# Kernel optimization log

Hardware: AMD Instinct MI355X
Metric: run time of the kernel (lower is better)

## Reference

```python
import math
import jax
import jax.numpy as jnp
from jax import lax
import numpy as np

D_MODEL = 1024
BATCH = 4
SEQ = 8192
DEPTH = 2

D_MIX = D_MODEL
GROUP_W = D_MIX // 4
HEAD_DIM = 64
GLA_HEADS = GROUP_W // HEAD_DIM
GLA_GATE_RANK = 16
GLA_GATE_NORMALIZER = 16.0
GLA_CHUNK = 64
FOX_HEADS = GROUP_W // HEAD_DIM
FOX_BLOCK = 128
SSM_HEADS = GROUP_W // HEAD_DIM
SSM_HEAD_DIM = HEAD_DIM
SSM_GROUPS = 2
SSM_STATE = 128
SSM_CONV = 4
SSM_CHUNK = 128
SSM_XBC = GROUP_W + 2 * SSM_GROUPS * SSM_STATE
SC_GROUPS = 4
SC_CONV = 3
D_FF = 2816
EPS = 1e-6

GLA_COLS = 4 * GROUP_W + GLA_GATE_RANK
FOX_COLS = 3 * GROUP_W + FOX_HEADS
SSM_COLS = GROUP_W + SSM_XBC + SSM_HEADS
SC_COLS = 3 * GROUP_W
IN_COLS = GLA_COLS + FOX_COLS + SSM_COLS + SC_COLS


def rms_norm(x, g):
    xf = x.astype(jnp.float32)
    y = xf * lax.rsqrt(jnp.mean(xf * xf, axis=-1, keepdims=True) + EPS)
    return (y * g.astype(jnp.float32)).astype(x.dtype)


def headwise_rms(x, g, n):
    shp = x.shape
    y = rms_norm(x.reshape(shp[:-1] + (shp[-1] // n, n)), g.reshape(-1, n))
    return y.reshape(shp)


def swiglu(h, w_gate, w_up, w_down):
    return (jax.nn.silu(h @ w_gate) * (h @ w_up)) @ w_down


def causal_depthwise_conv(u, w):
    K, C = w.shape
    return lax.conv_general_dilated(
        u, w[:, None, :].astype(u.dtype), window_strides=(1,),
        padding=[(K - 1, 0)], dimension_numbers=('NWC', 'WIO', 'NWC'),
        feature_group_count=C)


def gla_mixer(q, k, v, g_out, g_lr, w_gate_up, b_gate, norm_g):
    dtype = q.dtype
    f32 = jnp.float32
    Bsz, L, _ = q.shape
    H, D, C = GLA_HEADS, HEAD_DIM, GLA_CHUNK
    NC = L // C
    log_a = jax.nn.log_sigmoid((g_lr @ w_gate_up + b_gate).astype(f32)) / GLA_GATE_NORMALIZER

    def chunked(t):
        return t.astype(f32).reshape(Bsz, NC, C, H, D)

    qc = chunked(q) * (D ** -0.5)
    kc, vc, gc = chunked(k), chunked(v), chunked(log_a)
    b = jnp.cumsum(gc, axis=2)
    b_last = b[:, :, -1]
    q_dec = qc * jnp.exp(b)
    k_dec = kc * jnp.exp(-b)
    causal = jnp.tril(jnp.ones((C, C), bool))
    att = jnp.einsum('bnihd,bnjhd->bnhij', q_dec, k_dec)
    att = jnp.where(causal, att, 0.0)
    o_intra = jnp.einsum('bnhij,bnjhv->bnihv', att, vc)
    k_to_end = kc * jnp.exp(b_last[:, :, None] - b)
    chunk_kv = jnp.einsum('bnjhd,bnjhv->nbhdv', k_to_end, vc)
    chunk_decay = jnp.exp(b_last).transpose(1, 0, 2, 3)

    def step(S, inp):
        kv, dec = inp
        return S * dec[..., None] + kv, S

    S0 = jnp.zeros((Bsz, H, D, D), f32)
    _, S_prev = lax.scan(step, S0, (chunk_kv, chunk_decay))
    o_inter = jnp.einsum('bnihd,nbhdv->bnihv', q_dec, S_prev)
    o = (o_intra + o_inter).reshape(Bsz, L, H * D)
    o = headwise_rms(o, norm_g, D) * jax.nn.silu(g_out.astype(f32))
    return o.astype(dtype)


def fox_mixer(q, k, v, f_logit, b_forget, q_norm, k_norm, out_norm):
    dtype = q.dtype
    f32 = jnp.float32
    Bsz, L, _ = q.shape
    H, D, T = FOX_HEADS, HEAD_DIM, FOX_BLOCK
    NB = L // T
    qh = rms_norm(q.astype(f32).reshape(Bsz, L, H, D), q_norm) * (D ** -0.5)
    kh = rms_norm(k.astype(f32).reshape(Bsz, L, H, D), k_norm)
    vh = v.astype(f32).reshape(Bsz, L, H, D)
    log_f = jax.nn.log_sigmoid(f_logit.astype(f32) + b_forget.astype(f32))
    F = jnp.cumsum(log_f, axis=1)
    q_blocks = qh.reshape(Bsz, NB, T, H, D).transpose(1, 0, 2, 3, 4)
    F_blocks = F.reshape(Bsz, NB, T, H).transpose(1, 0, 2, 3)
    F_keys = F.transpose(0, 2, 1)[:, :, None, :]
    k_pos = jnp.arange(L)

    def block(args):
        qb, Fb, i = args
        s = jnp.einsum('bqhd,bkhd->bhqk', qb, kh)
        s = s + (Fb.transpose(0, 2, 1)[..., None] - F_keys)
        q_pos = i * T + jnp.arange(T)
        s = jnp.where(k_pos[None, :] <= q_pos[:, None], s, -jnp.inf)
        p = jax.nn.softmax(s, axis=-1)
        return jnp.einsum('bhqk,bkhd->bqhd', p, vh)

    o = lax.map(block, (q_blocks, F_blocks, jnp.arange(NB)))
    o = o.transpose(1, 0, 2, 3, 4).reshape(Bsz, L, H * D)
    return headwise_rms(o, out_norm, D).astype(dtype)


def ssd_mixer(z, xbc, dt_raw, conv_w, conv_b, dt_bias, A_log, D_skip, norm_g):
    dtype = z.dtype
    f32 = jnp.float32
    Bsz, L, _ = z.shape
    H, P, G, N, Q = SSM_HEADS, SSM_HEAD_DIM, SSM_GROUPS, SSM_STATE, SSM_CHUNK
    NC = L // Q
    xbc = jax.nn.silu(causal_depthwise_conv(xbc, conv_w) + conv_b).astype(f32)
    xs = xbc[..., :GROUP_W].reshape(Bsz, L, H, P)
    Bm = jnp.repeat(xbc[..., GROUP_W:GROUP_W + G * N].reshape(Bsz, L, G, N), H // G, axis=2)
    Cm = jnp.repeat(xbc[..., GROUP_W + G * N:].reshape(Bsz, L, G, N), H // G, axis=2)
    dt = jax.nn.softplus(dt_raw.astype(f32) + dt_bias.astype(f32))
    A = -jnp.exp(A_log.astype(f32))
    a = (dt * A).reshape(Bsz, NC, Q, H).transpose(0, 3, 1, 2)
    Xd = (xs * dt[..., None]).reshape(Bsz, NC, Q, H, P)
    Bc = Bm.reshape(Bsz, NC, Q, H, N)
    Cc = Cm.reshape(Bsz, NC, Q, H, N)
    a_cs = jnp.cumsum(a, axis=-1)
    causal = jnp.tril(jnp.ones((Q, Q), bool))
    seg = a_cs[..., :, None] - a_cs[..., None, :]
    Lmat = jnp.exp(jnp.where(causal, seg, -jnp.inf))
    scores = jnp.einsum('bcihn,bcjhn->bhcij', Cc, Bc) * Lmat
    y_diag = jnp.einsum('bhcij,bcjhp->bcihp', scores, Xd)
    decay_to_end = jnp.exp(a_cs[..., -1:] - a_cs)
    chunk_states = jnp.einsum('bcjhn,bhcj,bcjhp->cbhpn', Bc, decay_to_end, Xd)
    chunk_decay = jnp.exp(a_cs[..., -1]).transpose(2, 0, 1)

    def step(S, inp):
        st, dec = inp
        return S * dec[..., None, None] + st, S

    S0 = jnp.zeros((Bsz, H, P, N), f32)
    _, S_prev = lax.scan(step, S0, (chunk_states, chunk_decay))
    y_off = jnp.einsum('bcihn,cbhpn,bhci->bcihp', Cc, S_prev, jnp.exp(a_cs))
    y = (y_diag + y_off).reshape(Bsz, L, H, P) + xs * D_skip.astype(f32)[:, None]
    y = y.reshape(Bsz, L, H * P) * jax.nn.silu(z.astype(f32))
    return headwise_rms(y, norm_g, GROUP_W // G).astype(dtype)


def short_conv_mixer(b_gate, c_gate, val, conv_w, out_norm):
    y = b_gate * causal_depthwise_conv(c_gate * val, conv_w)
    return headwise_rms(y, out_norm, GROUP_W // SC_GROUPS)


def hybrid_mixing(h, w_in, gla_w_gate_up, gla_b_gate, gla_norm,
                  fox_b_forget, fox_q_norm, fox_k_norm, fox_out_norm,
                  ssm_conv_w, ssm_conv_b, ssm_dt_bias, ssm_A_log, ssm_D, ssm_norm,
                  sc_conv_w, sc_out_norm, w_out):
    proj = h @ w_in
    sizes = ([GROUP_W] * 4 + [GLA_GATE_RANK] + [GROUP_W] * 3 + [FOX_HEADS]
             + [GROUP_W, SSM_XBC, SSM_HEADS] + [GROUP_W] * 3)
    cuts = [int(c) for c in np.cumsum(sizes)[:-1]]
    (a_q, a_k, a_v, a_g, a_lr, b_q, b_k, b_v, b_f,
     c_z, c_xbc, c_dt, d_b, d_c, d_v) = jnp.split(proj, cuts, axis=-1)
    y_a = gla_mixer(a_q, a_k, a_v, a_g, a_lr, gla_w_gate_up, gla_b_gate, gla_norm)
    y_b = fox_mixer(b_q, b_k, b_v, b_f, fox_b_forget, fox_q_norm, fox_k_norm, fox_out_norm)
    y_c = ssd_mixer(c_z, c_xbc, c_dt, ssm_conv_w, ssm_conv_b, ssm_dt_bias, ssm_A_log, ssm_D, ssm_norm)
    y_d = short_conv_mixer(d_b, d_c, d_v, sc_conv_w, sc_out_norm)
    y = jnp.concatenate([y_a, y_b, y_c, y_d], axis=-1).astype(h.dtype)
    return y @ w_out


def setup_inputs(seed: int = 0) -> dict:
    key = jax.random.key(seed)
    k = jax.random.split(key, 27)
    f32 = jnp.float32
    Ld = DEPTH

    def nrm(kk, shape, scale):
        return jax.random.normal(kk, shape, f32) * scale

    def gain(kk, shape):
        return 1.0 + 0.02 * jax.random.normal(kk, shape, f32)

    dt0 = jnp.exp(jax.random.uniform(k[16], (Ld, SSM_HEADS), f32, math.log(1e-3), math.log(1e-1)))
    return {
        'x': nrm(k[0], (BATCH, SEQ, D_MODEL), 1.0),
        'ffn1_norm': gain(k[1], (Ld, D_MODEL)),
        'ffn1_w_gate': nrm(k[2], (Ld, D_MODEL, D_FF), D_MODEL ** -0.5),
        'ffn1_w_up': nrm(k[3], (Ld, D_MODEL, D_FF), D_MODEL ** -0.5),
        'ffn1_w_down': nrm(k[4], (Ld, D_FF, D_MODEL), D_FF ** -0.5),
        'mix_norm': gain(k[5], (Ld, D_MODEL)),
        'w_in': nrm(k[6], (Ld, D_MODEL, IN_COLS), D_MODEL ** -0.5),
        'gla_w_gate_up': nrm(k[7], (Ld, GLA_GATE_RANK, GROUP_W), GLA_GATE_RANK ** -0.5),
        'gla_b_gate': nrm(k[8], (Ld, GROUP_W), 0.1),
        'gla_norm': gain(k[9], (Ld, GROUP_W)),
        'fox_b_forget': 2.0 + nrm(k[10], (Ld, FOX_HEADS), 0.1),
        'fox_q_norm': gain(k[11], (Ld, HEAD_DIM)),
        'fox_k_norm': gain(k[12], (Ld, HEAD_DIM)),
        'fox_out_norm': gain(k[13], (Ld, GROUP_W)),
        'ssm_conv_w': nrm(k[14], (Ld, SSM_CONV, SSM_XBC), SSM_CONV ** -0.5),
        'ssm_conv_b': nrm(k[15], (Ld, SSM_XBC), 0.02),
        'ssm_dt_bias': dt0 + jnp.log(-jnp.expm1(-dt0)),
        'ssm_A_log': jnp.log(jax.random.uniform(k[17], (Ld, SSM_HEADS), f32, 1.0, 16.0)),
        'ssm_D': 1.0 + nrm(k[18], (Ld, SSM_HEADS), 0.1),
        'ssm_norm': gain(k[19], (Ld, GROUP_W)),
        'sc_conv_w': nrm(k[20], (Ld, SC_CONV, GROUP_W), SC_CONV ** -0.5),
        'sc_out_norm': gain(k[21], (Ld, GROUP_W)),
        'w_out': nrm(k[22], (Ld, D_MIX, D_MODEL), D_MIX ** -0.5),
        'ffn2_norm': gain(k[23], (Ld, D_MODEL)),
        'ffn2_w_gate': nrm(k[24], (Ld, D_MODEL, D_FF), D_MODEL ** -0.5),
        'ffn2_w_up': nrm(k[25], (Ld, D_MODEL, D_FF), D_MODEL ** -0.5),
        'ffn2_w_down': nrm(k[26], (Ld, D_FF, D_MODEL), D_FF ** -0.5),
    }


def reference(x, ffn1_norm, ffn1_w_gate, ffn1_w_up, ffn1_w_down,
              mix_norm, w_in, gla_w_gate_up, gla_b_gate, gla_norm,
              fox_b_forget, fox_q_norm, fox_k_norm, fox_out_norm,
              ssm_conv_w, ssm_conv_b, ssm_dt_bias, ssm_A_log, ssm_D, ssm_norm,
              sc_conv_w, sc_out_norm, w_out,
              ffn2_norm, ffn2_w_gate, ffn2_w_up, ffn2_w_down):
    for l in range(DEPTH):
        x = x + 0.5 * swiglu(rms_norm(x, ffn1_norm[l]), ffn1_w_gate[l], ffn1_w_up[l], ffn1_w_down[l])
        h = rms_norm(x, mix_norm[l])
        x = x + hybrid_mixing(h, w_in[l], gla_w_gate_up[l], gla_b_gate[l], gla_norm[l],
                              fox_b_forget[l], fox_q_norm[l], fox_k_norm[l], fox_out_norm[l],
                              ssm_conv_w[l], ssm_conv_b[l], ssm_dt_bias[l], ssm_A_log[l],
                              ssm_D[l], ssm_norm[l], sc_conv_w[l], sc_out_norm[l], w_out[l])
        x = x + 0.5 * swiglu(rms_norm(x, ffn2_norm[l]), ffn2_w_gate[l], ffn2_w_up[l], ffn2_w_down[l])
    return x
```

## Files before the change

### kernel.hip

```cpp
#include <hip/hip_runtime.h>
#include <hip/hip_cooperative_groups.h>
#include <cstdio>
#include <cstdint>
namespace cg = cooperative_groups;
namespace pg8 {
#define PG8_LAS __attribute__((address_space(3)))
typedef unsigned short bf16_t;
typedef short bf16x8 __attribute__((ext_vector_type(8)));
typedef float f32x4 __attribute__((ext_vector_type(4)));
typedef unsigned u32x4 __attribute__((ext_vector_type(4)));
constexpr int BM = 256, BK = 64, HALF = 128, HTB = HALF * BK * 2  , STAGE_BYTES = 8 * HTB, NXCD = 8, WGM = 8;

__host__ __device__ __forceinline__ int lds_byte(int r, int c) { const int st = (r >> 4) * 2 + (c >> 5), rr = r & 15, cc = c & 31, ob = rr * 64 + cc * 2; return st * 1024 + (ob ^ (((ob >> 9) & 1) << 5)); }
__host__ __device__ __forceinline__ void stage_rc(int b, int& R, int& C) { const int st = b / 1024, sb = b % 1024, swz = sb ^ (((sb >> 9) & 1) << 5); R = (st >> 1) * 16 + swz / 64; C = (st & 1) * 32 + (swz % 64) / 2; }
__host__ __device__ __forceinline__ int perm32(int rho) { const int n = rho >> 4, i = rho & 15; return 8 * (i >> 2) + 4 * n + (i & 3); }

struct Unit { int pm, pn; };
struct Gemm { const bf16_t* A; const bf16_t* Bt; int M, N, K; };

struct StaticOrder {
    int nM, nN, nwg, G, c;
    __host__ __device__ void init(int M, int N, int G_, int c_) { nM = M / BM; nN = N / BM; nwg = nM * nN; G = G_; c = c_; }
    __host__ __device__ bool next(int i, Unit& u) const {
        const long L = (long)i * G + c; if (L >= nwg) return false;
// ... 463 lines not shown
#pragma unroll
    for (int vt = 0; vt < 2; ++vt)
#pragma unroll
        for (int g = 0; g < 4; ++g) { u32x2 w; w.x = pk2(o[vt][4 * g], o[vt][4 * g + 1]); w.y = pk2(o[vt][4 * g + 2], o[vt][4 * g + 3]);
            lds_st<u32x2>(st, r32 * STG_ROW + (32 * vt + 8 * g + 4 * hi) * 2, w); }
}
__device__ __forceinline__ void load8f(const float* p, float (&o)[8]) { const f32x4 a = *(const f32x4*)p, b = *(const f32x4*)(p + 4); o[0] = a.x; o[1] = a.y; o[2] = a.z; o[3] = a.w; o[4] = b.x; o[5] = b.y; o[6] = b.z; o[7] = b.w; }
__device__ __forceinline__ bf16x8 ldg_f32_as_bf16x8(const float* p) { const f32x4 a = *(const f32x4*)p, b = *(const f32x4*)(p + 4); return pack8(a.x, a.y, a.z, a.w, b.x, b.y, b.z, b.w); }
__device__ __forceinline__ u32x4 pack8u(const float (&v)[8]) { u32x4 w; w.x = pk2(v[0], v[1]); w.y = pk2(v[2], v[3]); w.z = pk2(v[4], v[5]); w.w = pk2(v[6], v[7]); return w; }


__device__ __forceinline__ void small_gates_unit(const Ctx& C0, const bf16* Xb, const bf16* Wt, const unsigned long long* rs, bf16* P, int unit) {
    const Ctx C = relaunder(C0);
    typedef float f32x4v __attribute__((ext_vector_type(4)));
    const int r16 = C.lane & 15, kq = C.lane >> 4, m0 = 16 * unit;
    const bf16* ap = Wt + (size_t)(NPG + r16) * D + 8 * kq; const bf16* bp = Xb + (size_t)(m0 + r16) * D + 8 * kq;
    f32x4v acc0 = (f32x4v){0.f, 0.f, 0.f, 0.f}, acc1 = acc0;
#pragma unroll 1
    for (int half = 0; half < 2; ++half) {
        bf16x8 a0[16], a1[16], bb[16];
#pragma unroll
        for (int s = 0; s < 16; ++s) { const int ko = 32 * (16 * half + s); a0[s] = *(const bf16x8*)(ap + ko); a1[s] = *(const bf16x8*)(ap + (size_t)16 * D + ko); bb[s] = *(const bf16x8*)(bp + ko); }
#pragma unroll
        for (int s = 0; s < 16; ++s) { acc0 = __builtin_amdgcn_mfma_f32_16x16x32_bf16(a0[s], bb[s], acc0, 0, 0, 0); acc1 = __builtin_amdgcn_mfma_f32_16x16x32_bf16(a1[s], bb[s], acc1, 0, 0, 0); }
    }
    const float rstd = rsqrtf((float)rs[m0 + r16] * (1.0f / 1048576.0f) * (1.0f / 1024.0f) + EPS);
    bf16* o = P + (size_t)(m0 + r16) * NP + NPG + 4 * kq;
    { u32x2 w; w.x = pk2(acc0[0] * rstd, acc0[1] * rstd); w.y = pk2(acc0[2] * rstd, acc0[3] * rstd); *(u32x2*)o = w; }
    if (kq < 2) { u32x2 w; w.x = pk2(acc1[0] * rstd, acc1[1] * rstd); w.y = pk2(acc1[2] * rstd, acc1[3] * rstd); *(u32x2*)(o + 16) = w; }
}
__device__ __forceinline__ f32x4 sc_cv(const bf16* P, int m, int c) {
    const u32x2 a = *(const u32x2*)(P + (size_t)m * NP + PC_DC + c), b = *(const u32x2*)(P + (size_t)m * NP + PC_DV + c);
    return (f32x4){lo16(a.x) * lo16(b.x), hi16(a.x) * hi16(b.x), lo16(a.y) * lo16(b.y), hi16(a.y) * hi16(b.y)};
}
__device__ __forceinline__ void sc_unit(const Ctx& C0, const bf16* P, bf16* Y, const float* cw, const float* gn, int wu) {
    const Ctx C = relaunder(C0);
    const int c = 4 * C.lane, m0 = 32 * wu, t0 = m0 & (L - 1);
    const f32x4 w0 = *(const f32x4*)(cw + c), w1 = *(const f32x4*)(cw + 256 + c), w2 = *(const f32x4*)(cw + 512 + c), g = *(const f32x4*)(gn + c);
    f32x4 p2 = (f32x4){0.f, 0.f, 0.f, 0.f}, p1 = p2;
    if (t0 > 0) { p2 = sc_cv(P, m0 - 2, c); p1 = sc_cv(P, m0 - 1, c); }
    for (int i = 0; i < 32; ++i) {
        const int m = m0 + i; const f32x4 cv = sc_cv(P, m, c);
        const u32x2 bb = *(const u32x2*)(P + (size_t)m * NP + PC_DB + c);
        const f32x4 bg = (f32x4){lo16(bb.x), hi16(bb.x), lo16(bb.y), hi16(bb.y)};
        const f32x4 y = bg * (w0 * p2 + w1 * p1 + w2 * cv);
        float ss = (y.x * y.x + y.y * y.y) + (y.z * y.z + y.w * y.w);
        ss += __shfl_xor(ss, 1); ss += __shfl_xor(ss, 2); ss += __shfl_xor(ss, 4); ss += __shfl_xor(ss, 8);
        const float rstd = rsqrtf(ss * (1.f / 64.f) + EPS);
        u32x2 w; w.x = pk2(y.x * rstd * g.x, y.y * rstd * g.y); w.y = pk2(y.z * rstd * g.z, y.w * rstd * g.w);
        *(u32x2*)(Y + (size_t)m * D + 768 + c) = w;
        p2 = p1; p1 = cv;
    }
}
__device__ __forceinline__ void foxprep_unit(const Ctx& C0, const bf16* P, bf16* Vt, float* Fraw, const float* bfor, int wu) {
    const Ctx C = relaunder(C0);
    const int lane = C.lane, c = 4 * lane, h = lane >> 4, d = c & 63, m0 = 32 * wu, b = m0 / L, t0 = m0 & (L - 1);
    for (int i8 = 0; i8 < 4; ++i8) {
        u32x2 vraw[8];
#pragma unroll
        for (int j = 0; j < 8; ++j) vraw[j] = *(const u32x2*)(P + (size_t)(m0 + 8 * i8 + j) * NP + PC_BV + c);
        bf16* vrow = Vt + ((size_t)((b * 4 + h) * 64 + d)) * L + t0 + 8 * i8;
        u32x4 e0, e1, e2, e3;
#define FP_LO(a, b) (((a) & 0xffffu) | ((b) << 16))
#define FP_HI(a, b) (((a) >> 16) | ((b) & 0xffff0000u))
        e0.x = FP_LO(vraw[0].x, vraw[1].x); e0.y = FP_LO(vraw[2].x, vraw[3].x); e0.z = FP_LO(vraw[4].x, vraw[5].x); e0.w = FP_LO(vraw[6].x, vraw[7].x);
        e1.x = FP_HI(vraw[0].x, vraw[1].x); e1.y = FP_HI(vraw[2].x, vraw[3].x); e1.z = FP_HI(vraw[4].x, vraw[5].x); e1.w = FP_HI(vraw[6].x, vraw[7].x);
        e2.x = FP_LO(vraw[0].y, vraw[1].y); e2.y = FP_LO(vraw[2].y, vraw[3].y); e2.z = FP_LO(vraw[4].y, vraw[5].y); e2.w = FP_LO(vraw[6].y, vraw[7].y);
        e3.x = FP_HI(vraw[0].y, vraw[1].y); e3.y = FP_HI(vraw[2].y, vraw[3].y); e3.z = FP_HI(vraw[4].y, vraw[5].y); e3.w = FP_HI(vraw[6].y, vraw[7].y);
#undef FP_LO
#undef FP_HI
        *(u32x4*)(vrow) = e0; *(u32x4*)(vrow + L) = e1; *(u32x4*)(vrow + 2 * L) = e2; *(u32x4*)(vrow + 3 * L) = e3;
        if (lane < 32) { const int j = lane >> 2, hh = lane & 3; const int m = m0 + 8 * i8 + j;
            const float f = bf2f(P[(size_t)m * NP + PC_BF + hh]) + bfor[hh];
            Fraw[(size_t)(b * 4 + hh) * L + t0 + 8 * i8 + j] = logsigmoid(f); }
    }
}

constexpr int G_QD = 0, G_KD = 33792, G_VT = 67584, G_GLR = 104448, G_TOT = 108544, G_STG = 110592;
constexpr int GROW = 528, TROW = 144;
__device__ __forceinline__ float gla_la(ldsp GLR, int t, const float (&w2)[16], float bg) {
    float z = bg;
#pragma unroll
    for (int r4 = 0; r4 < 4; ++r4) { const f32x4 gl = lds_ld<f32x4>(GLR, (t * 16 + r4 * 4) * 4); z += gl.x * w2[4 * r4] + gl.y * w2[4 * r4 + 1] + gl.z * w2[4 * r4 + 2] + gl.w * w2[4 * r4 + 3]; }
    const float ls = fminf(z, 0.f) - __logf(1.0f + __expf(-fabsf(z)));
    return ls * (1.f / 16.f);
}
__device__ __forceinline__ void gla_gate(const Ctx& C, ldsp GLR, ldsp TOT, const bf16* P, const float* w2g, const float* bgate, int m0, int c, int th, float (&bb)[32], float& blast) {
    for (int e = C.tid; e < 1024; e += NTHREADS) { const int t = e >> 4, r = e & 15; lds_st<float>(GLR, e * 4, bf2f(P[(size_t)(m0 + t) * NP + PC_ALR + r])); }
    float w2[16];
#pragma unroll
    for (int r = 0; r < 16; ++r) w2[r] = w2g[r * 256 + c];
    const float bg = bgate[c];
    __syncthreads();
    float run = 0.f;
#pragma unroll
    for (int i = 0; i < 32; ++i) { run += gla_la(GLR, 32 * th + i, w2, bg); bb[i] = run; if (i & 1) __builtin_amdgcn_sched_barrier(0); }
    lds_st<float>(TOT, (th * 256 + c) * 4, run);
    __syncthreads();
    const float t0 = lds_ld<float>(TOT, c * 4), t1 = lds_ld<float>(TOT, (256 + c) * 4);
    if (th) {
#pragma unroll
        for (int i = 0; i < 32; ++i) bb[i] += t0;
    }
    blast = t0 + t1;
}
__device__ __forceinline__ void gla_passA(const Ctx& C0, const bf16* P, float* GST, float* GD, const float* w2g, const float* bgate, int unit) {
    const Ctx C = relaunder(C0);
    const int b = unit >> 7, n = unit & 127, m0 = b * L + 64 * n, c = C.tid & 255, th = C.tid >> 8;
    __syncthreads();
    const ldsp QD = lds_opaque(C.lds + G_QD), KD = lds_opaque(C.lds + G_KD), VT_ = lds_opaque(C.lds + G_VT), GLR = lds_opaque(C.lds + G_GLR), TOT = lds_opaque(C.lds + G_TOT);
    bf16 rk[32], rv[32];
#pragma unroll
    for (int i = 0; i < 32; ++i) { const size_t ro = (size_t)(m0 + 32 * th + i) * NP; rk[i] = P[ro + PC_AK + c]; rv[i] = P[ro + PC_AV + c]; }
// ... 178 lines not shown
    __syncthreads();
    const int w = C.wave, hh = w >> 2, it = w & 3, r32 = C.lane & 31, hi = C.lane >> 5, h = 2 * g + hh;
    const float acs_i = lds_ld<float>(SM, (S_ACS - S_AS) + (hh * 128 + 32 * it + r32) * 4);
    f32x16 o[2]; o[0] = (f32x16){}; o[1] = (f32x16){};
    u32x4 xpre[4], zpre[4];
#pragma unroll
    for (int q4 = 0; q4 < 4; ++q4) { const int m_ = m0 + 32 * it + 8 * q4 + (C.lane >> 3); const int ch_ = 8 * (C.lane & 7);
        xpre[q4] = *(const u32x4*)(XS + (size_t)m_ * 256 + g * 128 + hh * 64 + ch_); zpre[q4] = *(const u32x4*)(P + (size_t)m_ * NP + PC_CZ + g * 128 + hh * 64 + ch_); }
#pragma unroll
    for (int s = 0; s < 8; ++s) { const bf16x8 cf = lds_ld<bf16x8>(SC, (32 * it + r32) * SROW + (16 * s + 8 * hi) * 2);
#pragma unroll
        for (int pt = 0; pt < 2; ++pt) o[pt] = MFMA32(sfr[pt][s], cf, o[pt]); }
    { const float ei = __expf(acs_i);
#pragma unroll
      for (int r = 0; r < 16; ++r) { o[0][r] *= ei; o[1][r] *= ei; } }
    for (int jt = 0; jt <= it; ++jt) {
        f32x16 X = (f32x16){};
#pragma unroll
        for (int s = 0; s < 8; ++s) { const bf16x8 bf = lds_ld<bf16x8>(SB, (32 * jt + r32) * SROW + (16 * s + 8 * hi) * 2);
            const bf16x8 cf = lds_ld<bf16x8>(SC, (32 * it + r32) * SROW + (16 * s + 8 * hi) * 2); X = MFMA32(bf, cf, X); }
#pragma unroll
        for (int r = 0; r < 16; ++r) { const int jl = 32 * jt + crow(r, hi); const float aj = lds_ld<float>(SM, (S_ACS - S_AS) + (hh * 128 + jl) * 4);
            X[r] = (jl <= 32 * it + r32) ? X[r] * __expf(acs_i - aj) : 0.f; }
#pragma unroll
        for (int s2 = 0; s2 < 2; ++s2) { const bf16x8 pf = pack8(X[8 * s2], X[8 * s2 + 1], X[8 * s2 + 2], X[8 * s2 + 3], X[8 * s2 + 4], X[8 * s2 + 5], X[8 * s2 + 6], X[8 * s2 + 7]);
#pragma unroll
            for (int pt = 0; pt < 2; ++pt) { const int ao = (hh * 64 + 32 * pt + r32) * SROW + (32 * jt + 16 * s2 + 4 * hi) * 2;
                const bf16x8 af = cat2(lds_ld<u32x2>(SX, ao), lds_ld<u32x2>(SX, ao + 16)); o[pt] = MFMA32(af, pf, o[pt]); } }
    }
    ldsp stg = C.lds + S_STG + w * STG_BYTES;
    stage_write(stg, o, r32, hi);
    asm volatile("s_waitcnt lgkmcnt(0)" ::: "memory");
    float yy[4][8]; const float Dh = Dsk[h]; const int ch = 8 * (C.lane & 7);
#pragma unroll
    for (int q4 = 0; q4 < 4; ++q4) { const int row = 8 * q4 + (C.lane >> 3); const int m = m0 + 32 * it + row;
        float xs[8], z[8]; unpack8(lds_ld<u32x4>(stg, row * STG_ROW + ch * 2), yy[q4]); unpack8(xpre[q4], xs); unpack8(zpre[q4], z);
        float ss = 0.f;
#pragma unroll
        for (int e = 0; e < 8; ++e) { yy[q4][e] = (yy[q4][e] + xs[e] * Dh) * silu(z[e]); ss += yy[q4][e] * yy[q4][e]; }
        ss += __shfl_xor(ss, 1); ss += __shfl_xor(ss, 2); ss += __shfl_xor(ss, 4);
        if ((C.lane & 7) == 0) lds_st<float>(SM, (S_SSX - S_AS) + ((hh * 4 + it) * 32 + row) * 4, ss); }
    __syncthreads();
    float gn[8]; load8f(gnorm + g * 128 + hh * 64 + ch, gn);
#pragma unroll
    for (int q4 = 0; q4 < 4; ++q4) { const int row = 8 * q4 + (C.lane >> 3); const int m = m0 + 32 * it + row;
        const float ss = lds_ld<float>(SM, (S_SSX - S_AS) + ((0 * 4 + it) * 32 + row) * 4) + lds_ld<float>(SM, (S_SSX - S_AS) + ((1 * 4 + it) * 32 + row) * 4);
        const float rstd = rsqrtf(ss * (1.f / 128.f) + EPS);
#pragma unroll
        for (int e = 0; e < 8; ++e) yy[q4][e] = yy[q4][e] * rstd * gn[e];
        *(u32x4*)(Y + (size_t)m * D + 512 + g * 128 + hh * 64 + ch) = pack8u(yy[q4]); }
}

constexpr int F_FS = 0, F_BUF = 32768, F_KROW = 144, F_VROW = 400, F_KB = 192 * F_KROW, F_BUFB = F_KB + 64 * F_VROW, F_STG = F_BUF, F_FLAG = F_BUF + 2 * F_BUFB;
__device__ __forceinline__ u32x4 fox_knorm(u32x4 raw, const float (&g)[8]) {
    float v[8]; unpack8(raw, v); float ss = 0.f;
#pragma unroll
    for (int e = 0; e < 8; ++e) ss += v[e] * v[e];
    ss += __shfl_xor(ss, 1); ss += __shfl_xor(ss, 2); ss += __shfl_xor(ss, 4);
    const float r = rsqrtf(ss * (1.f / 64.f) + EPS);
#pragma unroll
    for (int e = 0; e < 8; ++e) v[e] = v[e] * r * g[e];
    return pack8u(v);
}
__device__ __forceinline__ void fox_attn_unit(const Ctx& C0, const bf16* P, const bf16* Vt, const float* Fl, bf16* Y, const float* qn, const float* kn, const float* on, int unit) {
    const Ctx C = relaunder(C0);
    const int bh = unit >> 5, qb = unit & 31, b = bh >> 2, h = bh & 3, q0 = qb * 256, nk = q0 + 256, w = C.wave, r32 = C.lane & 31, hi = C.lane >> 5;
    __syncthreads();
    const float* Flg = Fl + (size_t)bh * L;
    { f32x4 fv[4];
#pragma unroll
      for (int k = 0; k < 4; ++k) { const int i = 4 * C.tid + 4 * NTHREADS * k; if (i < nk) fv[k] = *(const f32x4*)(Flg + i); }
#pragma unroll
      for (int k = 0; k < 4; ++k) { const int i = 4 * C.tid + 4 * NTHREADS * k; if (i < nk) lds_st<f32x4>(C.lds, F_FS + i * 4, fv[k]); } }
    float gm = fabsf(qn[C.lane]), km = fabsf(kn[C.lane]);
#pragma unroll
    for (int o_ = 1; o_ < 64; o_ <<= 1) { gm = fmaxf(gm, __shfl_xor(gm, o_)); km = fmaxf(km, __shfl_xor(km, o_)); }
    __syncthreads();
    const int q0w = q0 + 32 * w, ktlast = (q0w + 31) >> 6, ktlast_b = 4 * qb + 3;
    const float TH = 16.f * LOG2E * gm * km + 64.f;
    int lo, lo_b;
    { const float Fq0 = lds_ld<float>(C.lds, F_FS + q0w * 4); int a_ = 0, hb = ktlast;
      while (a_ < hb) { const int mid = (a_ + hb) >> 1; if (Fq0 - lds_ld<float>(C.lds, F_FS + (64 * mid + 63) * 4) >= -TH) hb = mid; else a_ = mid + 1; } lo = a_; }
    { const float Fq0 = lds_ld<float>(C.lds, F_FS + q0 * 4); int a_ = 0, hb = q0 >> 6;
      while (a_ < hb) { const int mid = (a_ + hb) >> 1; if (Fq0 - lds_ld<float>(C.lds, F_FS + (64 * mid + 63) * 4) >= -TH) hb = mid; else a_ = mid + 1; } lo_b = a_; }
    const float Flq = lds_ld<float>(C.lds, F_FS + (q0w + r32) * 4);
    const size_t mb = (size_t)b * L;
    bf16x8 qr[4];
    { u32x4 qraw[4]; float qv[4][8], qg[4][8]; float ss = 0.f;
#pragma unroll
      for (int d0 = 0; d0 < 4; ++d0) { qraw[d0] = *(const u32x4*)(P + (mb + q0w + r32) * NP + PC_BQ + h * 64 + 16 * d0 + 8 * hi); load8f(qn + 16 * d0 + 8 * hi, qg[d0]); }
#pragma unroll
      for (int d0 = 0; d0 < 4; ++d0) { unpack8(qraw[d0], qv[d0]);
#pragma unroll
        for (int e = 0; e < 8; ++e) ss += qv[d0][e] * qv[d0][e]; }
      ss += __shfl_xor(ss, 32);
      const float rq = rsqrtf(ss * (1.f / 64.f) + EPS) * (0.125f * LOG2E);
#pragma unroll
      for (int d0 = 0; d0 < 4; ++d0) {
#pragma unroll
        for (int e = 0; e < 8; ++e) qv[d0][e] = qv[d0][e] * rq * qg[d0][e];
        qr[d0] = __builtin_bit_cast(bf16x8, pack8u(qv[d0])); } }
    float kg8[8]; load8f(kn + (C.tid & 7) * 8, kg8);
    float mrun = -INFINITY, lrun = 0.f; f32x16 o[2]; o[0] = (f32x16){}; o[1] = (f32x16){};
    const int qrow = q0w + r32;
    const int nch = (ktlast_b - lo_b + 3) / 3;
    u32x4 st[6];
    const bf16* kg = P + (mb + (C.tid >> 3)) * NP + PC_BK + h * 64 + (C.tid & 7) * 8;
    const int vd = C.tid / 24, vs = C.tid % 24;
    const ldsp BUF = lds_opaque(C.lds + F_BUF);
#define FOX_LOAD(c_) do { const int kt0_ = lo_b + 3 * (c_); \
        _Pragma("unroll") for (int i = 0; i < 3; ++i) { if (kt0_ + i <= ktlast_b) st[i] = *(const u32x4*)(kg + (size_t)(64 * (kt0_ + i)) * NP); } \
        _Pragma("unroll") for (int i = 0; i < 3; ++i) { const int p_ = C.tid + 512 * i, d_ = p_ / 24, sg_ = p_ % 24; if (kt0_ + (sg_ >> 3) <= ktlast_b) st[3 + i] = *(const u32x4*)(Vt + ((size_t)(bh * 64 + d_)) * L + 64 * kt0_ + sg_ * 8); } } while (0)
#define FOX_STORE(c_, par_) do { const int kt0_ = lo_b + 3 * (c_); const int bo_ = ((par_) & 1) * F_BUFB; \
        _Pragma("unroll") for (int i = 0; i < 3; ++i) { if (kt0_ + i <= ktlast_b) lds_st<u32x4>(BUF, bo_ + ((C.tid >> 3) + 64 * i) * F_KROW + (C.tid & 7) * 16, fox_knorm(st[i], kg8)); } \
        _Pragma("unroll") for (int i = 0; i < 3; ++i) { const int p_ = C.tid + 512 * i, d_ = p_ / 24, sg_ = p_ % 24; if (kt0_ + (sg_ >> 3) <= ktlast_b) lds_st<u32x4>(BUF, bo_ + F_KB + d_ * F_VROW + sg_ * 16, st[3 + i]); } } while (0)
    (void)vd; (void)vs;
    const float qkb = 8.f * LOG2E * gm * km;
    if (C.tid == 0) lds_st<unsigned>(C.lds, F_FLAG, 0u);
    FOX_LOAD(nch - 1); FOX_STORE(nch - 1, 0);
    __syncthreads();
    bool active = true;
    for (int ci = 0; ci < nch; ++ci) {
        const int c = nch - 1 - ci;
        if (c > 0) FOX_LOAD(c - 1);
        const int bo = (ci & 1) * F_BUFB;
        for (int tl = 2; tl >= 0; --tl) {
            const int kt = lo_b + 3 * c + tl;
            if (!active || kt > ktlast) continue;
            if (kt < lo || __all(qkb + (Flq - lds_ld<float>(C.lds, F_FS + (64 * kt + 63) * 4)) < mrun - 48.f)) {
                active = false; if (C.lane == 0) __hip_atomic_fetch_add((LAS unsigned*)(C.lds + F_FLAG), 1u, __ATOMIC_RELAXED, __HIP_MEMORY_SCOPE_WORKGROUP); continue; }
            const int kbase = bo + (64 * tl + r32) * F_KROW + 16 * hi;
            f32x16 s0 = (f32x16){}, s1 = (f32x16){};
#pragma unroll
            for (int d0 = 0; d0 < 4; ++d0) { const bf16x8 k0 = lds_ld<bf16x8>(BUF, kbase + 32 * d0), k1 = lds_ld<bf16x8>(BUF, kbase + 32 * F_KROW + 32 * d0); s0 = MFMA32(k0, qr[d0], s0); s1 = MFMA32(k1, qr[d0], s1); }
#pragma unroll
            for (int g = 0; g < 4; ++g) { const f32x4 fa = lds_ld<f32x4>(C.lds, F_FS + (64 * kt + 8 * g + 4 * hi) * 4), fb = lds_ld<f32x4>(C.lds, F_FS + (64 * kt + 32 + 8 * g + 4 * hi) * 4);
                s0[4 * g] += Flq - fa.x; s0[4 * g + 1] += Flq - fa.y; s0[4 * g + 2] += Flq - fa.z; s0[4 * g + 3] += Flq - fa.w;
                s1[4 * g] += Flq - fb.x; s1[4 * g + 1] += Flq - fb.y; s1[4 * g + 2] += Flq - fb.z; s1[4 * g + 3] += Flq - fb.w; }
            if (64 * kt + 63 > q0w) {
#pragma unroll
                for (int r = 0; r < 16; ++r) { const int key = 64 * kt + crow(r, hi); if (key > qrow) s0[r] = -INFINITY; if (key + 32 > qrow) s1[r] = -INFINITY; }
            }
            float mx = fmaxf(s0[0], s1[0]);
#pragma unroll
            for (int r = 1; r < 16; ++r) mx = fmaxf(mx, fmaxf(s0[r], s1[r]));
            mx = fmaxf(mx, __shfl_xor(mx, 32));
            const float mnew = fmaxf(mrun, mx), alpha = __builtin_amdgcn_exp2f(mrun - mnew); mrun = mnew;
            float rs = 0.f;
#pragma unroll
            for (int r = 0; r < 16; ++r) { s0[r] = __builtin_amdgcn_exp2f(s0[r] - mnew); s1[r] = __builtin_amdgcn_exp2f(s1[r] - mnew); rs += s0[r] + s1[r]; }
            lrun = lrun * alpha + rs;
#pragma unroll
            for (int r = 0; r < 16; ++r) { o[0][r] *= alpha; o[1][r] *= alpha; }
            const int vbase = bo + F_KB + r32 * F_VROW + (64 * tl + 4 * hi) * 2;
#pragma unroll
            for (int s2 = 0; s2 < 2; ++s2) {
                const bf16x8 p0 = pack8(s0[8 * s2], s0[8 * s2 + 1], s0[8 * s2 + 2], s0[8 * s2 + 3], s0[8 * s2 + 4], s0[8 * s2 + 5], s0[8 * s2 + 6], s0[8 * s2 + 7]);
                const bf16x8 p1 = pack8(s1[8 * s2], s1[8 * s2 + 1], s1[8 * s2 + 2], s1[8 * s2 + 3], s1[8 * s2 + 4], s1[8 * s2 + 5], s1[8 * s2 + 6], s1[8 * s2 + 7]);
#pragma unroll
                for (int dt = 0; dt < 2; ++dt) { const int vo = vbase + dt * 32 * F_VROW + 32 * s2;
                    const bf16x8 a0 = cat2(lds_ld<u32x2>(BUF, vo), lds_ld<u32x2>(BUF, vo + 16)), a1 = cat2(lds_ld<u32x2>(BUF, vo + 64), lds_ld<u32x2>(BUF, vo + 80));
                    o[dt] = MFMA32(a0, p0, o[dt]); o[dt] = MFMA32(a1, p1, o[dt]); }
            }
        }
        if (c > 0) FOX_STORE(c - 1, ci + 1);
        __syncthreads();
        if (lds_ld<unsigned>(C.lds, F_FLAG) >= 8u) break;
// ... 75 lines not shown

__global__ void __launch_bounds__(NTHREADS) mega(Args a) {
    extern __shared__ __attribute__((aligned(16))) unsigned char lds_raw[];
    cg::grid_group grid = cg::this_grid();
    LAS unsigned char* glds = (LAS unsigned char*)lds_raw;
    float* X = a.out;
    volatile LAS unsigned* bst = (volatile LAS unsigned*)((ldsp)lds_raw + LDS_BYTES - 64);
    if (threadIdx.x < 16) bst[threadIdx.x] = 0u;
    __syncthreads();
    XcdBarrier bar = xcd_barrier_post((unsigned*)a.ws, bst); unsigned nbar = 0u;

    if (a.ph_hi < 0) grid.sync();
    for (int ph = a.ph_lo; ph < a.ph_hi; ++ph) {
        Ctx C; { int tid_ = threadIdx.x, blk_ = blockIdx.x, nblk_ = gridDim.x; unsigned char* ws_ = a.ws;
            asm volatile("" : "+v"(tid_)); asm volatile("" : "+s"(blk_), "+s"(nblk_), "+s"(ws_));
            C.ws = ws_; C.lds = (ldsp)lds_raw; C.tid = tid_; C.lane = tid_ & 63; C.wave = __builtin_amdgcn_readfirstlane(tid_ >> 6); C.nblk = nblk_; C.blk = blk_; }
        unsigned char* ws = C.ws;
        bf16* XN = (bf16*)(ws + WS_XN); bf16* HP = (bf16*)(ws + WS_HP); bf16* VT = (bf16*)(ws + WS_VT); bf16* YB = (bf16*)X; bf16* GSB = (bf16*)((unsigned char*)X + 64 * MiB); bf16* SSB = (bf16*)((unsigned char*)X + 80 * MiB);
        float* GST = (float*)(ws + WS_GST); float* GD = (float*)(ws + WS_GD); float* SST = (float*)(ws + WS_SST); float* SD = (float*)(ws + WS_SD);
        float* FRAW = (float*)(ws + WS_FRAW); float* FL = (float*)(ws + WS_FL); bf16* XS = (bf16*)(ws + WS_XS); unsigned long long* RS = (unsigned long long*)(ws + WS_RS);
        if (ph == 0) {
            for (int rep = 0; rep < DUPN(6); ++rep) { if (EN(0)) prologue(C, a); }
            for (int i = C.blk * NTHREADS + C.tid; i < (NLAYER * 3 - 1) * M / 2; i += C.nblk * NTHREADS) ((u32x4*)(RS + M))[i] = (u32x4){0u, 0u, 0u, 0u};
            norm_phase(C, in_ptr(a, 0), XN, RS);
        } else {
            const int q = ph - 1, l = q / 9, s = q % 9;
            unsigned char* wb = ws + WS_W + (size_t)l * W_LSTRIDE;
            if (s == 0 || s == 7) {
                pg8::Gemm g{XN, (const bf16*)(wb + (s == 0 ? WO_1U : WO_2U)), M, NUP, D}; pg8::StaticOrder S; S.init(M, NUP, C.nblk, C.blk);
                pg8::EpiSwiglu E{HP, FF, RS + (size_t)(l * 3 + (s == 0 ? 0 : 2)) * M};
                for (int rep = 0; rep < DUPN(1); ++rep) { if (EN(2)) pg8::gemm_phase<pg8::EpiSwiglu, pg8::StaticOrder, true, true>(glds, g, S, E); }
            } else if (s == 1 || s == 8 || s == 6) {
                const bf16* A = (s == 6) ? YB : HP; const int K = (s == 6) ? D : FF;
                const bf16* Bt = (const bf16*)(wb + (s == 1 ? WO_1D : s == 6 ? WO_OUT : WO_2D));
                unsigned long long* rsn = (s == 1) ? RS + (size_t)(l * 3 + 1) * M : (s == 6) ? RS + (size_t)(l * 3 + 2) * M : (l + 1 < NLAYER) ? RS + (size_t)((l + 1) * 3) * M : nullptr;
                float* outf = (s == 8 && l + 1 == NLAYER) ? X : nullptr;
                pg8::Gemm g{A, Bt, M, D, K}; pg8::StaticOrder S; S.init(M, D, C.nblk, C.blk);
                pg8::EpiResid E{XN, outf, D, (s == 6) ? 1.0f : 0.5f, rsn};
                if (EN(3)) pg8::gemm_phase<pg8::EpiResid, pg8::StaticOrder, true, true>(glds, g, S, E);
            } else if (s == 2) {
                pg8::Gemm g{XN, (const bf16*)(wb + WO_IN), M, NPG, D}; pg8::StaticOrder S; S.init(M, NPG, C.nblk, C.blk);
                pg8::EpiRowScale E{HP, NP, RS + (size_t)(l * 3 + 1) * M};
                for (int rep = 0; rep < DUPN(2); ++rep) { if (EN(4)) pg8::gemm_phase<pg8::EpiRowScale, pg8::StaticOrder, true, true>(glds, g, S, E); }
                for (int u = C.blk * 8 + C.wave; u < M / 16; u += C.nblk * 8) small_gates_unit(C, XN, (const bf16*)(wb + WO_IN), RS + (size_t)(l * 3 + 1) * M, HP, u);
            } else if (s == 3) {
                const int vblk = (C.nblk % 8 == 0) ? (C.blk % 8) * (C.nblk / 8) + C.blk / 8 : C.blk;
                for (int u = vblk; u < 1024; u += C.nblk) {
                    if (u < 512) { if (EN(5)) REPT(5) gla_passA(C, HP, GST, GD, in_ptr(a, 7) + l * 16 * 256, in_ptr(a, 8) + l * 256, u); }
                    else if (EN(6)) REPT(6) ssd_passA(C, HP, XS, SST, SD, in_ptr(a, 14) + l * 4 * 768, in_ptr(a, 15) + l * 768, in_ptr(a, 16) + l * 4, in_ptr(a, 17) + l * 4, u - 512);
                }
                const int gw = C.blk * 8 + C.wave, NGW = C.nblk * 8;
                for (int u = gw; u < 2048; u += NGW) {
                    if (u < 1024) { if (EN(7)) REPT(7) sc_unit(C, HP, YB, in_ptr(a, 20) + l * 3 * 256, in_ptr(a, 21) + l * 256, u); }
                    else if (EN(8)) foxprep_unit(C, HP, VT, FRAW, in_ptr(a, 10) + l * 4, u - 1024);
                }
            } else if (s == 4) {
                if (EN(9)) scan_phase(C, GST, GD, GSB, SST, SD, SSB, FRAW, FL);
            } else {
                const int vblk = (C.nblk % 8 == 0) ? (C.blk % 8) * (C.nblk / 8) + C.blk / 8 : C.blk;
                for (int u = vblk; u < 1536; u += C.nblk) {
                    if (u < 512) { if (EN(10)) REPT(10) fox_attn_unit(C, HP, VT, FL, YB, in_ptr(a, 11) + l * 64, in_ptr(a, 12) + l * 64, in_ptr(a, 13) + l * 256, u); }
                    else if (u < 1024) { if (EN(11)) REPT(11) ssd_passC(C, HP, XS, SSB, YB, in_ptr(a, 14) + l * 4 * 768, in_ptr(a, 15) + l * 768, in_ptr(a, 16) + l * 4, in_ptr(a, 17) + l * 4, in_ptr(a, 18) + l * 4, in_ptr(a, 19) + l * 256, u - 512); }
                    else if (EN(12)) REPT(12) gla_passC(C, HP, GSB, YB, in_ptr(a, 7) + l * 16 * 256, in_ptr(a, 8) + l * 256, in_ptr(a, 9) + l * 256, u - 1024);
                }
            }
        }
        if (ph + 1 < a.ph_hi) { xcd_barrier_flatrel(bar, nbar); if (DUPN(5) == 2) xcd_barrier_flatrel(bar, nbar); }
    }
}

extern "C" void kernel_launch(void* const* d_in, const int* in_sizes, int n_in, void* d_out, int out_size, void* d_ws, size_t ws_size, hipStream_t stream) {
    static int grid = 0;
    if (grid == 0) {
        if (n_in != 27 || out_size != M * D || ws_size < WS_END) { fprintf(stderr, "kernel_launch: unexpected shapes (n_in %d out %d ws %zu)\n", n_in, out_size, ws_size); grid = -1; return; }
        int dev = 0, cus = 0, per_cu = 0;
        (void)hipGetDevice(&dev); (void)hipDeviceGetAttribute(&cus, hipDeviceAttributeMultiprocessorCount, dev);
        (void)hipFuncSetAttribute((const void*)mega, hipFuncAttributeMaxDynamicSharedMemorySize, LDS_BYTES);
        (void)hipOccupancyMaxActiveBlocksPerMultiprocessor(&per_cu, (const void*)mega, NTHREADS, LDS_BYTES);
        if (per_cu < 1) per_cu = 1;
        (void)hipGetLastError();
        grid = cus * per_cu;
    }
    if (grid < 0) return;
    Args a{};
    for (int i = 0; i < 27; ++i) a.in[i] = (const float*)d_in[i];
    a.out = (float*)d_out; a.ws = (unsigned char*)d_ws;
#if MK_PER_PHASE
    for (int ph = 0; ph < NPHASE; ++ph) { a.ph_lo = ph; a.ph_hi = ph + 1; hipLaunchKernelGGL(mega, dim3(grid), dim3(NTHREADS), LDS_BYTES, stream, a); }
#else
    a.ph_lo = 0; a.ph_hi = NPHASE;
    (void)hipMemsetAsync(d_ws, 0, 16384, stream);
    void* args[] = {&a};
    hipError_t e = hipLaunchCooperativeKernel((const void*)mega, dim3(grid), dim3(NTHREADS), args, LDS_BYTES, stream);
    if (e != hipSuccess) fprintf(stderr, "cooperative launch failed: %s (grid %d)\n", hipGetErrorString(e), grid);
#endif
}
```

Before: 3.408 ms.

## Pre-normalize FoX q/k once in prep pass and rotate phase-5 unit order

Moves the per-head RMS normalization of FoX queries and keys, including the softmax scale on q, out of the attention unit and into the prep pass. The prep pass now writes the normalized q/k back into the projection buffer in place. Before this, every query block renormalized every key tile it loaded, so key normalization was repeated across many blocks. It also rotates the order in which odd-numbered blocks walk their phase-5 units, to mix attention, SSD and GLA work across blocks and balance load. The cost is an extra read/write pass over q/k in prep, and the results now depend on the in-place overwrite of HP happening before attention reads it.

Result: no change. 3.393 ms (-0.4%).

```diff
diff --git a/kernel.hip b/kernel.hip
--- a/kernel.hip
+++ b/kernel.hip
@@ -539,13 +539,26 @@
         p2 = p1; p1 = cv;
     }
 }
-__device__ __forceinline__ void foxprep_unit(const Ctx& C0, const bf16* P, bf16* Vt, float* Fraw, const float* bfor, int wu) {
+__device__ __forceinline__ void foxprep_unit(const Ctx& C0, bf16* P, bf16* Vt, float* Fraw, const float* qn, const float* kn, const float* bfor, int wu) {
     const Ctx C = relaunder(C0);
     const int lane = C.lane, c = 4 * lane, h = lane >> 4, d = c & 63, m0 = 32 * wu, b = m0 / L, t0 = m0 & (L - 1);
+    const f32x4 gq = *(const f32x4*)(qn + d), gk = *(const f32x4*)(kn + d);
+    const float C2 = 0.125f * LOG2E;
     for (int i8 = 0; i8 < 4; ++i8) {
         u32x2 vraw[8];
 #pragma unroll
-        for (int j = 0; j < 8; ++j) vraw[j] = *(const u32x2*)(P + (size_t)(m0 + 8 * i8 + j) * NP + PC_BV + c);
+        for (int j = 0; j < 8; ++j) {
+            const size_t ro = (size_t)(m0 + 8 * i8 + j) * NP;
+            const u32x2 qa = *(const u32x2*)(P + ro + PC_BQ + c), ka = *(const u32x2*)(P + ro + PC_BK + c); vraw[j] = *(const u32x2*)(P + ro + PC_BV + c);
+            const f32x4 q = (f32x4){lo16(qa.x), hi16(qa.x), lo16(qa.y), hi16(qa.y)}, k = (f32x4){lo16(ka.x), hi16(ka.x), lo16(ka.y), hi16(ka.y)};
+            float sq = (q.x * q.x + q.y * q.y) + (q.z * q.z + q.w * q.w), sk = (k.x * k.x + k.y * k.y) + (k.z * k.z + k.w * k.w);
+            sq += __shfl_xor(sq, 1); sk += __shfl_xor(sk, 1); sq += __shfl_xor(sq, 2); sk += __shfl_xor(sk, 2);
+            sq += __shfl_xor(sq, 4); sk += __shfl_xor(sk, 4); sq += __shfl_xor(sq, 8); sk += __shfl_xor(sk, 8);
+            const float rq = rsqrtf(sq * (1.f / 64.f) + EPS) * C2, rk = rsqrtf(sk * (1.f / 64.f) + EPS);
+            u32x2 wq, wk; wq.x = pk2(q.x * rq * gq.x, q.y * rq * gq.y); wq.y = pk2(q.z * rq * gq.z, q.w * rq * gq.w);
+            wk.x = pk2(k.x * rk * gk.x, k.y * rk * gk.y); wk.y = pk2(k.z * rk * gk.z, k.w * rk * gk.w);
+            *(u32x2*)(P + ro + PC_BQ + c) = wq; *(u32x2*)(P + ro + PC_BK + c) = wk;
+        }
         bf16* vrow = Vt + ((size_t)((b * 4 + h) * 64 + d)) * L + t0 + 8 * i8;
         u32x4 e0, e1, e2, e3;
 #define FP_LO(a, b) (((a) & 0xffffu) | ((b) << 16))
@@ -830,16 +843,6 @@
 }
 
 constexpr int F_FS = 0, F_BUF = 32768, F_KROW = 144, F_VROW = 400, F_KB = 192 * F_KROW, F_BUFB = F_KB + 64 * F_VROW, F_STG = F_BUF, F_FLAG = F_BUF + 2 * F_BUFB;
-__device__ __forceinline__ u32x4 fox_knorm(u32x4 raw, const float (&g)[8]) {
-    float v[8]; unpack8(raw, v); float ss = 0.f;
-#pragma unroll
-    for (int e = 0; e < 8; ++e) ss += v[e] * v[e];
-    ss += __shfl_xor(ss, 1); ss += __shfl_xor(ss, 2); ss += __shfl_xor(ss, 4);
-    const float r = rsqrtf(ss * (1.f / 64.f) + EPS);
-#pragma unroll
-    for (int e = 0; e < 8; ++e) v[e] = v[e] * r * g[e];
-    return pack8u(v);
-}
 __device__ __forceinline__ void fox_attn_unit(const Ctx& C0, const bf16* P, const bf16* Vt, const float* Fl, bf16* Y, const float* qn, const float* kn, const float* on, int unit) {
     const Ctx C = relaunder(C0);
     const int bh = unit >> 5, qb = unit & 31, b = bh >> 2, h = bh & 3, q0 = qb * 256, nk = q0 + 256, w = C.wave, r32 = C.lane & 31, hi = C.lane >> 5;
@@ -864,21 +867,8 @@
     const float Flq = lds_ld<float>(C.lds, F_FS + (q0w + r32) * 4);
     const size_t mb = (size_t)b * L;
     bf16x8 qr[4];
-    { u32x4 qraw[4]; float qv[4][8], qg[4][8]; float ss = 0.f;
-#pragma unroll
-      for (int d0 = 0; d0 < 4; ++d0) { qraw[d0] = *(const u32x4*)(P + (mb + q0w + r32) * NP + PC_BQ + h * 64 + 16 * d0 + 8 * hi); load8f(qn + 16 * d0 + 8 * hi, qg[d0]); }
-#pragma unroll
-      for (int d0 = 0; d0 < 4; ++d0) { unpack8(qraw[d0], qv[d0]);
-#pragma unroll
-        for (int e = 0; e < 8; ++e) ss += qv[d0][e] * qv[d0][e]; }
-      ss += __shfl_xor(ss, 32);
-      const float rq = rsqrtf(ss * (1.f / 64.f) + EPS) * (0.125f * LOG2E);
-#pragma unroll
-      for (int d0 = 0; d0 < 4; ++d0) {
-#pragma unroll
-        for (int e = 0; e < 8; ++e) qv[d0][e] = qv[d0][e] * rq * qg[d0][e];
-        qr[d0] = __builtin_bit_cast(bf16x8, pack8u(qv[d0])); } }
-    float kg8[8]; load8f(kn + (C.tid & 7) * 8, kg8);
+#pragma unroll
+    for (int d0 = 0; d0 < 4; ++d0) qr[d0] = *(const bf16x8*)(P + (mb + q0w + r32) * NP + PC_BQ + h * 64 + 16 * d0 + 8 * hi);
     float mrun = -INFINITY, lrun = 0.f; f32x16 o[2]; o[0] = (f32x16){}; o[1] = (f32x16){};
     const int qrow = q0w + r32;
     const int nch = (ktlast_b - lo_b + 3) / 3;
@@ -890,7 +880,7 @@
         _Pragma("unroll") for (int i = 0; i < 3; ++i) { if (kt0_ + i <= ktlast_b) st[i] = *(const u32x4*)(kg + (size_t)(64 * (kt0_ + i)) * NP); } \
         _Pragma("unroll") for (int i = 0; i < 3; ++i) { const int p_ = C.tid + 512 * i, d_ = p_ / 24, sg_ = p_ % 24; if (kt0_ + (sg_ >> 3) <= ktlast_b) st[3 + i] = *(const u32x4*)(Vt + ((size_t)(bh * 64 + d_)) * L + 64 * kt0_ + sg_ * 8); } } while (0)
 #define FOX_STORE(c_, par_) do { const int kt0_ = lo_b + 3 * (c_); const int bo_ = ((par_) & 1) * F_BUFB; \
-        _Pragma("unroll") for (int i = 0; i < 3; ++i) { if (kt0_ + i <= ktlast_b) lds_st<u32x4>(BUF, bo_ + ((C.tid >> 3) + 64 * i) * F_KROW + (C.tid & 7) * 16, fox_knorm(st[i], kg8)); } \
+        _Pragma("unroll") for (int i = 0; i < 3; ++i) { if (kt0_ + i <= ktlast_b) lds_st<u32x4>(BUF, bo_ + ((C.tid >> 3) + 64 * i) * F_KROW + (C.tid & 7) * 16, st[i]); } \
         _Pragma("unroll") for (int i = 0; i < 3; ++i) { const int p_ = C.tid + 512 * i, d_ = p_ / 24, sg_ = p_ % 24; if (kt0_ + (sg_ >> 3) <= ktlast_b) lds_st<u32x4>(BUF, bo_ + F_KB + d_ * F_VROW + sg_ * 16, st[3 + i]); } } while (0)
     (void)vd; (void)vs;
     const float qkb = 8.f * LOG2E * gm * km;
@@ -1072,13 +1062,14 @@
                 const int gw = C.blk * 8 + C.wave, NGW = C.nblk * 8;
                 for (int u = gw; u < 2048; u += NGW) {
                     if (u < 1024) { if (EN(7)) REPT(7) sc_unit(C, HP, YB, in_ptr(a, 20) + l * 3 * 256, in_ptr(a, 21) + l * 256, u); }
-                    else if (EN(8)) foxprep_unit(C, HP, VT, FRAW, in_ptr(a, 10) + l * 4, u - 1024);
+                    else if (EN(8)) foxprep_unit(C, HP, VT, FRAW, in_ptr(a, 11) + l * 64, in_ptr(a, 12) + l * 64, in_ptr(a, 10) + l * 4, u - 1024);
                 }
             } else if (s == 4) {
                 if (EN(9)) scan_phase(C, GST, GD, GSB, SST, SD, SSB, FRAW, FL);
             } else {
                 const int vblk = (C.nblk % 8 == 0) ? (C.blk % 8) * (C.nblk / 8) + C.blk / 8 : C.blk;
-                for (int u = vblk; u < 1536; u += C.nblk) {
+                const int nun = (1536 + C.nblk - 1 - vblk) / C.nblk, rot = (C.blk & 1) ? ((nun >= 3) ? nun / 3 : 0) : 0;
+                for (int k_ = 0; k_ < nun; ++k_) { const int u = vblk + ((k_ + rot) % nun) * C.nblk;
                     if (u < 512) { if (EN(10)) REPT(10) fox_attn_unit(C, HP, VT, FL, YB, in_ptr(a, 11) + l * 64, in_ptr(a, 12) + l * 64, in_ptr(a, 13) + l * 256, u); }
                     else if (u < 1024) { if (EN(11)) REPT(11) ssd_passC(C, HP, XS, SSB, YB, in_ptr(a, 14) + l * 4 * 768, in_ptr(a, 15) + l * 768, in_ptr(a, 16) + l * 4, in_ptr(a, 17) + l * 4, in_ptr(a, 18) + l * 4, in_ptr(a, 19) + l * 256, u - 512); }
                     else if (EN(12)) REPT(12) gla_passC(C, HP, GSB, YB, in_ptr(a, 7) + l * 16 * 256, in_ptr(a, 8) + l * 256, in_ptr(a, 9) + l * 256, u - 1024);
```
